# Optimization experiments

Hardware: AMD Instinct MI355X
Metric: run time of the kernel (lower is better)

The kernel has to match this reference:

```python
import math
import jax
import jax.numpy as jnp
from jax import lax
import numpy as np


D_MODEL = 1024
BATCH = 2
SEQ = 16384
DEPTH = 2

GRID_W = 64
CTX_LEN = 256
BRANCH_W = D_MODEL // 2
N_BRANCH = 3
EPS = 1e-6
GLA_HEADS = 4
GLA_DV = BRANCH_W // GLA_HEADS
GLA_DK = GLA_DV // 2
GLA_KW = GLA_HEADS * GLA_DK
GLA_VW = GLA_HEADS * GLA_DV
GLA_RANK = 16
GLA_GATE_NORM = 16.0
GLA_CHUNK = 64
ATTN_HD = 64
ATTN_HEADS = BRANCH_W // ATTN_HD
ATTN_KV_HEADS = ATTN_HEADS // 4
ATTN_GROUP = ATTN_HEADS // ATTN_KV_HEADS
ATTN_QW = ATTN_HEADS * ATTN_HD
ATTN_KVW = ATTN_KV_HEADS * ATTN_HD
Q_BLOCK = 128
ROPE_THETA = 10000.0
HY_W = BRANCH_W
HY_ORDER = 2
HY_EMB = 33
HY_BANDS = (HY_EMB - 1) // 2
HY_FFN = 64
HY_SHORT = 3
HY_MOD_SHIFT = 0.05
HY_DECAY_SHORT_PCT = 0.3
HY_DECAY_LONG_PCT = 1.5
HY_DECAY_TARGET = 1e-2
N_FILT = 2 * HY_ORDER * HY_W
SPLITS = (GLA_KW, GLA_KW, GLA_VW, GLA_VW, GLA_RANK, GLA_RANK,
          ATTN_QW, ATTN_KVW, ATTN_KVW, ATTN_QW,
          (HY_ORDER + 1) * HY_W, HY_W,
          N_BRANCH * D_MODEL)
N_IN = sum(SPLITS)


def rms_norm(a):
    af = a.astype(jnp.float32)
    return (af * lax.rsqrt(jnp.mean(af * af, axis=-1, keepdims=True) + EPS)).astype(a.dtype)


def heads(a, n):
    return a.reshape(a.shape[:-1] + (n, a.shape[-1] // n))


def rev(a):
    return a[:, ::-1]


def split_proj(p):
    idx = [int(i) for i in np.cumsum(SPLITS)[:-1]]
    return jnp.split(p, idx, axis=-1)


def axial_rope_angles(L):
    t = jnp.arange(L)
    row = (t // GRID_W).astype(jnp.float32)
    col = (t % GRID_W).astype(jnp.float32)
    half = ATTN_HD // 2
    inv = ROPE_THETA ** (-jnp.arange(0, half, 2, dtype=jnp.float32) / half)
    return jnp.concatenate([row[:, None] * inv, col[:, None] * inv], axis=-1)


def apply_rope(a, ang):
    af = a.astype(jnp.float32).reshape(a.shape[:-1] + (ATTN_HD // 2, 2))
    cos = jnp.cos(ang)[None, :, None, :]
    sin = jnp.sin(ang)[None, :, None, :]
    a0, a1 = af[..., 0], af[..., 1]
    out = jnp.stack([a0 * cos - a1 * sin, a0 * sin + a1 * cos], axis=-1)
    return out.reshape(a.shape).astype(a.dtype)


def gla_decays(af, ab, wa_f, ba_f, wa_b, ba_b):
    gf = jax.nn.log_sigmoid((af @ wa_f + ba_f).astype(jnp.float32)) / GLA_GATE_NORM
    gb = jax.nn.log_sigmoid((ab @ wa_b + ba_b).astype(jnp.float32)) / GLA_GATE_NORM
    return heads(gf, GLA_HEADS), heads(gb, GLA_HEADS)


def gla_scan(q, k, v, g, s0):
    b_, L, H, _ = q.shape
    dv = v.shape[-1]
    nc = L // GLA_CHUNK

    def chunks(a):
        return a.reshape(b_, nc, GLA_CHUNK, H, a.shape[-1]).transpose(1, 0, 3, 2, 4)

    mask = jnp.tril(jnp.ones((GLA_CHUNK, GLA_CHUNK), dtype=bool))[:, :, None]

    def step(s, inp):
        qc, kc, vc, gc = inp
        bcum = jnp.cumsum(gc, axis=2)
        blast = bcum[:, :, -1:, :]
        diff = bcum[:, :, :, None, :] - bcum[:, :, None, :, :]
        decay = jnp.exp(jnp.where(mask, diff, -jnp.inf))
        att = jnp.einsum('bhid,bhjd,bhijd->bhij', qc, kc, decay)
        o = (jnp.einsum('bhij,bhjv->bhiv', att, vc)
             + jnp.einsum('bhid,bhdv->bhiv', qc * jnp.exp(bcum), s))
        s_new = (jnp.exp(blast[:, :, 0, :])[..., None] * s
                 + jnp.einsum('bhjd,bhjv->bhdv', kc * jnp.exp(blast - bcum), vc))
        return s_new, o

    s_fin, o = lax.scan(step, s0, (chunks(q), chunks(k), chunks(v), chunks(g)))
    o = o.transpose(1, 0, 3, 2, 4).reshape(b_, L, H, dv)
    return o, s_fin


def gla_final_state(k, v, g):
    bcum = jnp.cumsum(g, axis=1)
    w = jnp.exp(bcum[:, -1:] - bcum)
    return jnp.einsum('blhd,blhv->bhdv', k * w, v)


def gla_out(o, norm_w, z):
    o = rms_norm(o) * norm_w.astype(jnp.float32)
    return o.reshape(o.shape[:2] + (GLA_VW,)).astype(z.dtype) * jax.nn.silu(z)


def attend(qg, keys, vals):
    s = jnp.einsum('bqgrd,bkgd->bgrqk', qg, keys).astype(jnp.float32) * (ATTN_HD ** -0.5)
    p = jax.nn.softmax(s, axis=-1).astype(vals.dtype)
    return jnp.einsum('bgrqk,bkgd->bqgrd', p, vals)


def attn_latent(q, k, v, k_ctx, v_ctx):
    b_, L = q.shape[0], q.shape[1]
    nb = L // Q_BLOCK
    keys = jnp.concatenate([k, k_ctx], axis=1)
    vals = jnp.concatenate([v, v_ctx], axis=1)
    qb = q.reshape(b_, nb, Q_BLOCK, ATTN_KV_HEADS, ATTN_GROUP, ATTN_HD).transpose(1, 0, 2, 3, 4, 5)
    o = lax.map(lambda qblk: attend(qblk, keys, vals), qb)
    return o.transpose(1, 0, 2, 3, 4, 5).reshape(b_, L, ATTN_QW)


def qk_norm(a, gain):
    return rms_norm(a) * gain


def short_conv(u, w, bias):
    L = u.shape[1]
    pad = HY_SHORT // 2
    up = jnp.pad(u, ((0, 0), (pad, pad), (0, 0)))
    out = bias
    for i in range(HY_SHORT):
        out = out + up[:, i:i + L] * w[i]
    return out


def hyena_filters(L, f1_w, f1_b, f1_freq, f2_w, f2_b, f2_freq, f3_w):
    f32 = jnp.float32
    t = jnp.linspace(0.0, 1.0, L, dtype=f32)[:, None]
    w = 2.0 * math.pi * jnp.arange(L, dtype=f32)[:, None] / L
    fr = jnp.linspace(1e-4, HY_BANDS - 1, HY_BANDS, dtype=f32)[None]
    emb = jnp.concatenate([t, jnp.cos(fr * w), -jnp.sin(fr * w)], axis=-1)
    h = jnp.sin(f1_freq.astype(f32) * (emb @ f1_w.astype(f32) + f1_b.astype(f32)))
    h = jnp.sin(f2_freq.astype(f32) * (h @ f2_w.astype(f32) + f2_b.astype(f32)))
    h = h @ f3_w.astype(f32)
    deltas = jnp.abs(jnp.linspace(math.log(HY_DECAY_TARGET) / HY_DECAY_SHORT_PCT,
                                  math.log(HY_DECAY_TARGET) / HY_DECAY_LONG_PCT, N_FILT, dtype=f32))
    h = h * (jnp.exp(-t * deltas) + HY_MOD_SHIFT)
    h = h / jnp.sum(jnp.abs(h), axis=0, keepdims=True)
    return h.reshape(L, HY_ORDER, 2, HY_W)


def bidir_long_conv(z, hf, hb):
    L = z.shape[1]
    filt = jnp.concatenate([hf, jnp.zeros_like(hf[:1]), hb[:0:-1]], axis=0)
    ff = jnp.fft.rfft(filt, axis=0)
    zf = jnp.fft.rfft(z, n=2 * L, axis=1)
    return jnp.fft.irfft(zf * ff[None], n=2 * L, axis=1)[:, :L]


def hyena_mix(u, conv_w, conv_b, f1_w, f1_b, f1_freq, f2_w, f2_b, f2_freq, f3_w, skip):
    L = u.shape[1]
    u = short_conv(u, conv_w, conv_b)
    v, x1, x2 = jnp.split(u, HY_ORDER + 1, axis=-1)
    h = hyena_filters(L, f1_w, f1_b, f1_freq, f2_w, f2_b, f2_freq, f3_w)
    z = v.astype(jnp.float32)
    for o, gt in enumerate((x1, x2)):
        z = gt.astype(jnp.float32) * (bidir_long_conv(z, h[:, o, 0], h[:, o, 1])
                                      + skip[o].astype(jnp.float32) * z)
    return z.astype(u.dtype)


def merge_branches(y_gla, y_attn, y_hy, mg, w_g, w_a, w_h, w_o):
    m = jax.nn.sigmoid(mg.astype(jnp.float32)).astype(y_gla.dtype)
    m_g, m_a, m_h = jnp.split(m, N_BRANCH, axis=-1)
    y = m_g * (y_gla @ w_g) + m_a * (y_attn @ w_a) + m_h * (y_hy @ w_h)
    return y @ w_o


def setup_inputs(seed: int = 0) -> dict:
    key = jax.random.key(seed)
    ks = jax.random.split(key, 32)
    f32 = jnp.float32
    D = D_MODEL

    def nrm(k, shape, scale):
        return scale * jax.random.normal(k, shape, f32)

    return {
        'x': nrm(ks[0], (BATCH, SEQ, D), 1.0),
        'c': nrm(ks[1], (BATCH, D), 1.0),
        'ctx': nrm(ks[2], (BATCH, CTX_LEN, D), 1.0),
        'c_ctx': nrm(ks[3], (D,), 1.0),
        'w_ada': nrm(ks[4], (DEPTH, D, 3 * D), 0.5 * D ** -0.5),
        'b_ada': nrm(ks[5], (DEPTH, 3 * D), 0.02),
        'w_in': nrm(ks[6], (DEPTH, D, N_IN), D ** -0.5),
        'gla_wa_f': nrm(ks[7], (DEPTH, GLA_RANK, GLA_KW), GLA_RANK ** -0.5),
        'gla_ba_f': nrm(ks[8], (DEPTH, GLA_KW), 0.1),
        'gla_wa_b': nrm(ks[9], (DEPTH, GLA_RANK, GLA_KW), GLA_RANK ** -0.5),
        'gla_ba_b': nrm(ks[10], (DEPTH, GLA_KW), 0.1),
        'gla_norm': 1.0 + nrm(ks[11], (DEPTH, GLA_DV), 0.02),
        'attn_qnorm': 1.0 + nrm(ks[12], (DEPTH, ATTN_HD), 0.02),
        'attn_knorm': 1.0 + nrm(ks[13], (DEPTH, ATTN_HD), 0.02),
        'hy_conv_w': nrm(ks[14], (DEPTH, HY_SHORT, (HY_ORDER + 1) * HY_W), HY_SHORT ** -0.5),
        'hy_conv_b': nrm(ks[15], (DEPTH, (HY_ORDER + 1) * HY_W), 0.02),
        'hy_f1_w': nrm(ks[16], (DEPTH, HY_EMB, HY_FFN), HY_EMB ** -0.5),
        'hy_f1_b': nrm(ks[17], (DEPTH, HY_FFN), 0.1),
        'hy_f1_freq': 1.0 + nrm(ks[18], (DEPTH, HY_FFN), 0.02),
        'hy_f2_w': nrm(ks[19], (DEPTH, HY_FFN, HY_FFN), HY_FFN ** -0.5),
        'hy_f2_b': nrm(ks[20], (DEPTH, HY_FFN), 0.1),
        'hy_f2_freq': 1.0 + nrm(ks[21], (DEPTH, HY_FFN), 0.02),
        'hy_f3_w': nrm(ks[22], (DEPTH, HY_FFN, N_FILT), HY_FFN ** -0.5),
        'hy_skip': nrm(ks[23], (DEPTH, HY_ORDER, HY_W), 0.5),
        'w_br_gla': nrm(ks[24], (DEPTH, BRANCH_W, D), BRANCH_W ** -0.5),
        'w_br_attn': nrm(ks[25], (DEPTH, BRANCH_W, D), BRANCH_W ** -0.5),
        'w_br_hy': nrm(ks[26], (DEPTH, BRANCH_W, D), BRANCH_W ** -0.5),
        'w_out': nrm(ks[27], (DEPTH, D, D), D ** -0.5),
        'final_norm': 1.0 + nrm(ks[28], (D,), 0.02),
    }


def reference(x, c, ctx, c_ctx, w_ada, b_ada, w_in, gla_wa_f, gla_ba_f, gla_wa_b, gla_ba_b,
              gla_norm, attn_qnorm, attn_knorm, hy_conv_w, hy_conv_b, hy_f1_w, hy_f1_b,
              hy_f1_freq, hy_f2_w, hy_f2_b, hy_f2_freq, hy_f3_w, hy_skip, w_br_gla, w_br_attn,
              w_br_hy, w_out, final_norm):
    b_ = x.shape[0]
    L = x.shape[1]
    Lc = ctx.shape[1]
    ang = axial_rope_angles(L)
    s_lat = jax.nn.silu(c)
    s_ctx = jax.nn.silu(c_ctx)
    zero_state = jnp.zeros((b_, GLA_HEADS, GLA_DK, GLA_DV), jnp.float32)
    gla_scale = GLA_DK ** -0.5

    for l in range(DEPTH):
        need_ctx = l < DEPTH - 1
        shift, scale, gate = jnp.split(s_lat @ w_ada[l] + b_ada[l], 3, axis=-1)
        shift_c, scale_c, gate_c = jnp.split(s_ctx @ w_ada[l] + b_ada[l], 3, axis=-1)
# ... rest of the reference not shown
```

## Files before the change

### kernel.hip

```cpp
#include <hip/hip_runtime.h>
#include <hip/hip_cooperative_groups.h>
#include <cstdio>
namespace cg = cooperative_groups;

typedef unsigned short u16;
typedef __attribute__((ext_vector_type(8))) short bf16x8;
typedef __attribute__((ext_vector_type(16))) float f32x16;
typedef __attribute__((ext_vector_type(4))) unsigned u32x4;
typedef __attribute__((ext_vector_type(2))) unsigned u32x2;
#define DI __device__ __forceinline__
#define MFMA(a, b, c) __builtin_amdgcn_mfma_f32_32x32x16_bf16((a), (b), (c), 0, 0, 0)

#ifndef MULTI_LAUNCH
#define MULTI_LAUNCH 0
#endif

constexpr int D = 1024, NBATCH = 2, L = 16384, LC = 256, TB = L + LC, R = NBATCH * TB;
constexpr int NIN = 7968;
constexpr int NP = 2208;
constexpr int NCH = 2688;
constexpr int PC_GQ = 0, PC_GK = 256, PC_GZ = 512, PC_AF = 1024, PC_AQ = 1056, PC_AK = 1568, PC_AZ = 1696;
constexpr int CH_YU = 0, CH_YZ = 1536, CH_GV = 2048, CH_AV = 2560;
constexpr int NCK = 260;
constexpr float EPS = 1e-6f;
constexpr int NT = 512;
constexpr int LDT = 72;

constexpr size_t OFF_P = 0;
constexpr size_t OFF_CT = OFF_P + (size_t)R * NP * 2;
constexpr size_t OFF_H = OFF_CT + (size_t)NCH * 2 * TB * 2;
constexpr size_t OFF_FS = OFF_H + (size_t)R * 1024 * 2;
constexpr size_t OFF_WT = OFF_FS + (size_t)256 * 262144;
constexpr size_t WT_IN = (size_t)NIN * 1024 * 2, WT_BR = (size_t)1024 * 512 * 2, WT_OUT = (size_t)1024 * 1024 * 2;
constexpr size_t WT_LAYER = WT_IN + 3 * WT_BR + WT_OUT;
constexpr size_t OFF_H2T = OFF_WT + 2 * WT_LAYER;
constexpr size_t OFF_H2C = OFF_H2T + (size_t)2 * 64 * L * 4;
constexpr size_t OFF_MOD = OFF_H2C + (size_t)2 * 256 * 64 * 4;
constexpr size_t OFF_CTX1 = OFF_MOD + (size_t)2 * 3 * 3072 * 4;
constexpr size_t OFF_GD = OFF_CTX1 + (size_t)512 * 1024 * 4;
constexpr size_t OFF_PK = OFF_GD + (size_t)16 * NCK * 64 * 4;
constexpr int PK_WAF = 0, PK_BAF = 8192, PK_WAB = 8704, PK_BAB = 16896, PK_GN = 17408, PK_QN = 17664, PK_KN = 17792, PK_CW = 17920,
              PK_CB = 27136, PK_SK = 30208, PK_FN = 32256, PK_F3 = 33280, PK_END = 33280 + 262144;
constexpr size_t OFF_BAR = OFF_PK + (size_t)PK_END * 4;
constexpr size_t BAR_BYTES = 9 * 256;
constexpr size_t WS_END = OFF_BAR + 4096;
constexpr size_t OFF_GS = OFF_CT;
constexpr size_t OFF_Y = OFF_CT;
static_assert((size_t)16 * NCK * 8192 * 2 <= (size_t)1536 * 2 * TB * 2, "alias");
static_assert((size_t)R * 1024 * 2 <= (size_t)1536 * 2 * TB * 2, "alias");

constexpr int LDS_BYTES = 2 * (128 + 384) * 72 * 2 + 512;

struct Params {
  const float *x, *c, *ctx, *c_ctx, *w_ada, *b_ada, *w_in, *wa_f, *ba_f, *wa_b, *ba_b, *gla_norm, *qnorm, *knorm,
      *conv_w, *conv_b, *f1_w, *f1_b, *f1_freq, *f2_w, *f2_b, *f2_freq, *f3_w, *skip, *w_g, *w_a, *w_h, *w_o, *final_norm;
  float* out;
  char* ws;
  long long phase_lo, phase_hi;
};

typedef __attribute__((ext_vector_type(2))) float f32x2v;
typedef __attribute__((ext_vector_type(2))) __bf16 bf16x2v;
DI int my_tid() {
  int t = (int)threadIdx.x;
  asm volatile("" : "+v"(t));
  __builtin_assume(t >= 0 && t < NT);
  return t;
}
DI u16 f2bf(float x) { return __builtin_bit_cast(u16, (__bf16)x); }
DI float bf2f(u16 v) { return __uint_as_float(((unsigned)v) << 16); }
DI unsigned pack2(float a, float b) { f32x2v v = {a, b}; return __builtin_bit_cast(unsigned, __builtin_convertvector(v, bf16x2v)); }
DI float bflo(unsigned u) { return __uint_as_float(u << 16); }
DI float bfhi(unsigned u) { return __uint_as_float(u & 0xffff0000u); }
DI float silu_f(float x) { return x / (1.f + __expf(-x)); }
DI float wave_sum(float v) {
#pragma unroll
  for (int o = 32; o >= 1; o >>= 1) v += __shfl_xor(v, o);
  return v;
}
DI int crow(int reg, int h) { return (reg & 3) + 8 * (reg >> 2) + 4 * h; }
DI f32x16 zero16() { f32x16 z; for (int i = 0; i < 16; ++i) z[i] = 0.f; return z; }
DI bf16x8 pack8(const f32x16& x, int s) {
  u32x4 u;
  u.x = pack2(x[8 * s + 0], x[8 * s + 1]); u.y = pack2(x[8 * s + 2], x[8 * s + 3]);
  u.z = pack2(x[8 * s + 4], x[8 * s + 5]); u.w = pack2(x[8 * s + 6], x[8 * s + 7]);
  return __builtin_bit_cast(bf16x8, u);
}
DI bf16x8 ld2x64(const u16* p0, const u16* p1) {
  u32x2 a = *(const u32x2*)p0, b = *(const u32x2*)p1;
  u32x4 u; u.x = a.x; u.y = a.y; u.z = b.x; u.w = b.y;
  return __builtin_bit_cast(bf16x8, u);
}
DI float2 cmul(float2 a, float2 b) { return make_float2(a.x * b.x - a.y * b.y, a.x * b.y + a.y * b.x); }
DI float2 cadd(float2 a, float2 b) { return make_float2(a.x + b.x, a.y + b.y); }
DI float2 csub(float2 a, float2 b) { return make_float2(a.x - b.x, a.y - b.y); }

DI const float* xrow_in(const Params& p, int layer, int row) {
  int b = row / TB, tk = row - b * TB;
  if (tk < LC) return (layer == 0 ? p.ctx : (const float*)(p.ws + OFF_CTX1)) + (size_t)(b * LC + tk) * D;
  return (layer == 0 ? p.x : (const float*)p.out) + (size_t)(b * L + tk - LC) * D;
}
DI float* xrow_out(const Params& p, int row) {
  int b = row / TB, tk = row - b * TB;
  if (tk < LC) return (float*)(p.ws + OFF_CTX1) + (size_t)(b * LC + tk) * D;
  return p.out + (size_t)(b * L + tk - LC) * D;
}
DI const float* pk(const Params& p, int off) { return (const float*)(p.ws + OFF_PK) + off; }
DI int modvec_of(int row) { int b = row / TB, tk = row - b * TB; return tk < LC ? 2 : b; }

struct ALoadN {
  const u16* A; int lda;
  template <int BM> DI void fetch(u32x4 (&r)[BM / 64], int k0, int tid) const {
#pragma unroll
    for (int i = 0; i < BM / 64; ++i) { const int q = tid + NT * i; const unsigned off = (unsigned)((q >> 3) * lda + (q & 7) * 8); r[i] = *(const u32x4*)(A + off + k0); }
  }
  template <int BM> DI void commit(const u32x4 (&r)[BM / 64], u16* As, int tid) const {
#pragma unroll
    for (int i = 0; i < BM / 64; ++i) { int q = tid + NT * i; *(u32x4*)(As + (q >> 3) * LDT + (q & 7) * 8) = r[i]; }
  }
};
struct ALoadT {
  const u16* A; size_t chs;
  template <int BM> DI void fetch(u32x4 (&r)[BM / 64], int k0, int tid) const {
#pragma unroll
    for (int i = 0; i < 2; ++i) { const int q = tid + NT * i; const unsigned off = (unsigned)((q >> 4) * (int)chs + (q & 15) * 8); r[i] = *(const u32x4*)(A + off + (unsigned)(k0 * (int)chs)); }
  }
  template <int BM> DI void commit(const u32x4 (&r)[BM / 64], u16* As, int tid) const {
#pragma unroll
    for (int i = 0; i < 2; ++i) {
      int q = tid + NT * i; int ch = q >> 4, t0 = (q & 15) * 8;
      unsigned w[4] = {r[i].x, r[i].y, r[i].z, r[i].w};
#pragma unroll
      for (int e = 0; e < 4; ++e) { As[(t0 + 2 * e) * LDT + ch] = (u16)(w[e] & 0xffffu); As[(t0 + 2 * e + 1) * LDT + ch] = (u16)(w[e] >> 16); }
    }
  }
};

template <int BM, int KSU>
DI void gemm_compute(const u16* Ac, const u16* Bc, int wm, int wn, int r, int h, f32x16 (&acc)[BM / 128][2]) {
#pragma unroll KSU
  for (int ks = 0; ks < 4; ++ks) {
    bf16x8 a[BM / 128], b[2];
#pragma unroll
    for (int i = 0; i < BM / 128; ++i) a[i] = *(const bf16x8*)(Ac + (wm * (BM / 4) + i * 32 + r) * LDT + ks * 16 + h * 8);
#pragma unroll
    for (int j = 0; j < 2; ++j) b[j] = *(const bf16x8*)(Bc + (wn * 64 + j * 32 + r) * LDT + ks * 16 + h * 8);
#pragma unroll
    for (int i = 0; i < BM / 128; ++i)
#pragma unroll
      for (int j = 0; j < 2; ++j) acc[i][j] = MFMA(a[i], b[j], acc[i][j]);
  }
}
DI void fetch_b(u32x4 (&rb)[2], const u16* Bt, int ldb, int k0, int tid) {
#pragma unroll
  for (int i = 0; i < 2; ++i) { const int q = tid + NT * i; const unsigned off = (unsigned)((q >> 3) * ldb + (q & 7) * 8); rb[i] = *(const u32x4*)(Bt + off + k0); }
}
DI void commit_b(const u32x4 (&rb)[2], u16* Bs, int tid) {
#pragma unroll
  for (int i = 0; i < 2; ++i) { int q = tid + NT * i; *(u32x4*)(Bs + (q >> 3) * LDT + (q & 7) * 8) = rb[i]; }
}
template <int BM> struct GemmRegs { u32x4 ra0[BM / 64], rb0[2], ra1[BM / 64], rb1[2]; };
#define GFENCE asm volatile("" ::: "memory")
template <int BM, class AL>
DI void gemm_prime(GemmRegs<BM>& g, const AL& al, const u16* __restrict__ Bt, int ldb, char* smem) {
  u16* As0 = (u16*)smem;
  u16* Bs0 = As0 + 2 * BM * LDT;
  const int tid = my_tid();
  al.template fetch<BM>(g.ra0, 0, tid); fetch_b(g.rb0, Bt, ldb, 0, tid); GFENCE;
  al.template fetch<BM>(g.ra1, 64, tid); fetch_b(g.rb1, Bt, ldb, 64, tid); GFENCE;
  __syncthreads();
  al.template commit<BM>(g.ra0, As0, tid); commit_b(g.rb0, Bs0, tid);
  __syncthreads();
  al.template fetch<BM>(g.ra0, 128, tid); fetch_b(g.rb0, Bt, ldb, 128, tid); GFENCE;
}
template <int BM, class AL, int KSU, int K, class ALN>
DI void gemm_run(GemmRegs<BM>& g, const AL& al, const u16* __restrict__ Bt, int ldb, const ALN& aln, const u16* __restrict__ Btn, int ldbn,
                 bool hasnext, char* smem, f32x16 (&acc)[BM / 128][2]) {
  u16* As0 = (u16*)smem;
  u16* As1 = As0 + BM * LDT;
  u16* Bs0 = As0 + 2 * BM * LDT;
  u16* Bs1 = Bs0 + 128 * LDT;
  const int tid = my_tid(), lane = tid & 63, wid = tid >> 6, r = lane & 31, h = lane >> 5;
  const int wm = wid & 3, wn = wid >> 2;
  constexpr int KT = K >> 6;
#pragma unroll
  for (int kt = 0; kt < KT; kt += 2) {
    al.template commit<BM>(g.ra1, As1, tid); commit_b(g.rb1, Bs1, tid);
    GFENCE;
    if (kt + 3 < KT) { al.template fetch<BM>(g.ra1, (kt + 3) * 64, tid); fetch_b(g.rb1, Bt, ldb, (kt + 3) * 64, tid); GFENCE; }
    else if (hasnext) { aln.template fetch<BM>(g.ra1, (kt + 3 - KT) * 64, tid); fetch_b(g.rb1, Btn, ldbn, (kt + 3 - KT) * 64, tid); GFENCE; }
    gemm_compute<BM, KSU>(As0, Bs0, wm, wn, r, h, acc);
    __syncthreads();
    if (kt + 2 < KT) { al.template commit<BM>(g.ra0, As0, tid); commit_b(g.rb0, Bs0, tid); GFENCE; }
    else if (hasnext) { aln.template commit<BM>(g.ra0, As0, tid); commit_b(g.rb0, Bs0, tid); GFENCE; }
    if (kt + 4 < KT) { al.template fetch<BM>(g.ra0, (kt + 4) * 64, tid); fetch_b(g.rb0, Bt, ldb, (kt + 4) * 64, tid); GFENCE; }
    else if (hasnext) { aln.template fetch<BM>(g.ra0, (kt + 4 - KT) * 64, tid); fetch_b(g.rb0, Btn, ldbn, (kt + 4 - KT) * 64, tid); GFENCE; }
    gemm_compute<BM, KSU>(As1, Bs1, wm, wn, r, h, acc);
    __syncthreads();
  }
}

template <int BM, class AL, int KSU = 4, int K = 1024>
DI void gemm_tile(const AL& al, const u16* __restrict__ Bt, int ldb, char* smem, f32x16 (&acc)[BM / 128][2]) {
  GemmRegs<BM> g;
  gemm_prime<BM>(g, al, Bt, ldb, smem);
  gemm_run<BM, AL, KSU, K, AL>(g, al, Bt, ldb, al, Bt, ldb, false, smem, acc);
}

DI void phase0(const Params& p, char* smem) {
  const int tid = my_tid(), lane = tid & 63, wid = tid >> 6, bid = blockIdx.x, nb = gridDim.x;
  float* sm = (float*)smem;
  {
    float* PKW = (float*)(p.ws + OFF_PK);
    const int gt = bid * NT + tid, gn = nb * NT;
#define PKCP(src, off, cnt) for (int i = gt; i < (cnt); i += gn) PKW[(off) + i] = (src)[i];
    PKCP(p.wa_f, PK_WAF, 8192) PKCP(p.ba_f, PK_BAF, 512) PKCP(p.wa_b, PK_WAB, 8192) PKCP(p.ba_b, PK_BAB, 512)
    PKCP(p.gla_norm, PK_GN, 256) PKCP(p.qnorm, PK_QN, 128) PKCP(p.knorm, PK_KN, 128) PKCP(p.conv_w, PK_CW, 9216)
    PKCP(p.conv_b, PK_CB, 3072) PKCP(p.skip, PK_SK, 2048) PKCP(p.final_norm, PK_FN, 1024) PKCP(p.f3_w, PK_F3, 262144)
#undef PKCP
  }
  float* mod = (float*)(p.ws + OFF_MOD);
  for (int task = bid; task < 96; task += nb) {
    const int l = task / 48, cb = task % 48, col = cb * 64 + lane;
    const float* W = p.w_ada + (size_t)l * 1024 * 3072;
    float a0 = 0.f, a1 = 0.f, a2 = 0.f;
#pragma unroll 8
    for (int k = wid * 128; k < wid * 128 + 128; ++k) {
      float wv = W[(size_t)k * 3072 + col];
      a0 += silu_f(p.c[k]) * wv; a1 += silu_f(p.c[1024 + k]) * wv; a2 += silu_f(p.c_ctx[k]) * wv;
    }
    __syncthreads();
    sm[(wid * 3 + 0) * 64 + lane] = a0; sm[(wid * 3 + 1) * 64 + lane] = a1; sm[(wid * 3 + 2) * 64 + lane] = a2;
    __syncthreads();
    if (tid < 192) {
      int v = tid >> 6; float s = p.b_ada[l * 3072 + col];
      for (int w = 0; w < 8; ++w) s += sm[(w * 3 + v) * 64 + lane];
      mod[(l * 3 + v) * 3072 + col] = s;
    }
    __syncthreads();
  }
  for (int it = bid; it < (2 * TB) / 8; it += nb) {
    const int gr = it * 8 + wid, l = gr / TB, rr = gr - l * TB;
    const bool lat = rr < L; const int t = lat ? rr : rr - L; const int Lq = lat ? L : LC;
    float* em = sm + wid * 104; float* h1 = em + 40;
    __syncthreads();
    if (lane < 33) {
      float v;
      if (lane == 0) v = (float)t / (float)(Lq - 1);
      else {
        int bi = (lane - 1) & 15; float fr = 1e-4f + (float)bi * ((15.f - 1e-4f) / 15.f);
        float w = 6.283185307179586f * (float)t / (float)Lq;
        v = (lane <= 16) ? cosf(fr * w) : -sinf(fr * w);
      }
      em[lane] = v;
    }
    __syncthreads();
    {
      float a = p.f1_b[l * 64 + lane];
      for (int e = 0; e < 33; ++e) a += em[e] * p.f1_w[(l * 33 + e) * 64 + lane];
      h1[lane] = sinf(p.f1_freq[l * 64 + lane] * a);
    }
    __syncthreads();
    {
      float a = p.f2_b[l * 64 + lane];
      for (int i = 0; i < 64; ++i) a += h1[i] * p.f2_w[(l * 64 + i) * 64 + lane];
      float v = sinf(p.f2_freq[l * 64 + lane] * a);
      if (lat) ((u16*)(p.ws + OFF_H2T))[((size_t)l * 64 + lane) * L + t] = f2bf(v);
      else ((float*)(p.ws + OFF_H2C))[((size_t)l * 256 + t) * 64 + lane] = v;
    }
  }
  __syncthreads();
  {
    constexpr int T_IN = 16 * 249, T_BR = 8 * 32, T_OUT = 16 * 32, T_LAYER = T_IN + 3 * T_BR + T_OUT;
    auto decode = [&](int task, const float*& src, u16*& dst, int& K, int& N, int& k0, int& n0) {
      const int l = task / T_LAYER; int tt = task - l * T_LAYER;
      char* wt = p.ws + OFF_WT + (size_t)l * WT_LAYER;
      int kt, ntile;
      if (tt < T_IN) { src = p.w_in + (size_t)l * 1024 * NIN; dst = (u16*)wt; K = 1024; N = NIN; kt = tt / 249; ntile = tt % 249; }
      else if (tt < T_IN + 3 * T_BR) {
        tt -= T_IN; const int br = tt / T_BR; tt -= br * T_BR;
        src = (br == 0 ? p.w_g : (br == 1 ? p.w_a : p.w_h)) + (size_t)l * 512 * 1024; dst = (u16*)(wt + WT_IN + br * WT_BR);
        K = 512; N = 1024; kt = tt / 32; ntile = tt % 32;
      } else { tt -= T_IN + 3 * T_BR; src = p.w_o + (size_t)l * 1024 * 1024; dst = (u16*)(wt + WT_IN + 3 * WT_BR); K = 1024; N = 1024; kt = tt / 32; ntile = tt % 32; }
      k0 = kt * 64; n0 = ntile * 32;
    };
    float* tileA = sm;
    float* tileB = sm + 64 * 33;
    for (int task = bid; task < 2 * T_LAYER; task += 2 * nb) {
      const bool hasB = task + nb < 2 * T_LAYER;
      const float *sa, *sb = nullptr; u16 *da, *db = nullptr; int Ka, Na, k0a, n0a, Kb = 0, Nb = 0, k0b = 0, n0b = 0;
      decode(task, sa, da, Ka, Na, k0a, n0a);
      if (hasB) decode(task + nb, sb, db, Kb, Nb, k0b, n0b);
      float va[4], vb[4];
#pragma unroll
      for (int i = 0; i < 4; ++i) { const int kk = (tid >> 5) + 16 * i, nn = tid & 31; va[i] = sa[(size_t)(k0a + kk) * Na + n0a + nn]; vb[i] = hasB ? sb[(size_t)(k0b + kk) * Nb + n0b + nn] : 0.f; }
#pragma unroll
      for (int i = 0; i < 4; ++i) { const int kk = (tid >> 5) + 16 * i, nn = tid & 31; tileA[kk * 33 + nn] = va[i]; tileB[kk * 33 + nn] = vb[i]; }
      __syncthreads();
#pragma unroll
      for (int i = 0; i < 4; ++i) {
        const int nn = (tid >> 6) + 8 * i, kk = tid & 63;
        da[(size_t)(n0a + nn) * Ka + k0a + kk] = f2bf(tileA[kk * 33 + nn]);
        if (hasB) db[(size_t)(n0b + nn) * Kb + k0b + kk] = f2bf(tileB[kk * 33 + nn]);
      }
      __syncthreads();
    }
  }
}

DI void phase_norm(const Params& p, int l) {
  const int tid = my_tid(), lane = tid & 63, wid = tid >> 6;
  const float* mod = (const float*)(p.ws + OFF_MOD);
  u16* H = (u16*)(p.ws + OFF_H);
  for (int row = blockIdx.x * 8 + wid; row < R; row += gridDim.x * 8) {
    const float* src = xrow_in(p, l, row);
    const float* mv = mod + (l * 3 + modvec_of(row)) * 3072;
    float4 xv[4]; float ss = 0.f;
#pragma unroll
    for (int i = 0; i < 4; ++i) { xv[i] = *(const float4*)(src + (i * 64 + lane) * 4); ss += xv[i].x * xv[i].x + xv[i].y * xv[i].y + xv[i].z * xv[i].z + xv[i].w * xv[i].w; }
    ss = wave_sum(ss);
    const float rs = rsqrtf(ss * (1.f / 1024.f) + EPS);
#pragma unroll
    for (int i = 0; i < 4; ++i) {
      const int col = (i * 64 + lane) * 4;
      float4 sh = *(const float4*)(mv + col), sc = *(const float4*)(mv + 1024 + col);
      u32x2 o;
      o.x = pack2(xv[i].x * rs * (1.f + sc.x) + sh.x, xv[i].y * rs * (1.f + sc.y) + sh.y);
      o.y = pack2(xv[i].z * rs * (1.f + sc.z) + sh.z, xv[i].w * rs * (1.f + sc.w) + sh.w);
      *(u32x2*)(H + (size_t)row * 1024 + col) = o;
    }
  }
}

DI void phase_proj(const Params& p, int l, char* smem) {
  const int tid = my_tid(), lane = tid & 63, wid = tid >> 6, r = lane & 31, h = lane >> 5, wm = wid & 3, wn = wid >> 2;
  const u16* H = (const u16*)(p.ws + OFF_H);
  const u16* WT = (const u16*)(p.ws + OFF_WT + (size_t)l * WT_LAYER);
  u16* P = (u16*)(p.ws + OFF_P);
  u16* CT = (u16*)(p.ws + OFF_CT);
  u16* Tt = (u16*)smem;
  constexpr int LDE = 260;
  const int xcd = blockIdx.x & 7, nloc = gridDim.x >> 3;
  for (int q = blockIdx.x >> 3; q < 5 * 156; q += nloc) {
    const int g = q / 156, rem = q - g * 156, nt = rem >> 2, mt = (g * 4 + (rem & 3)) * 8 + xcd;
    if (mt >= 130) continue;
    const int m0 = mt * 256, n0 = nt * 128;
    f32x16 acc[2][2];
#pragma unroll
// ... 600 lines not shown
  for (int o = 32; o >= 1; o >>= 1) { gqm = fmaxf(gqm, __shfl_xor(gqm, o)); gkm = fmaxf(gkm, __shfl_xor(gkm, o)); }
  const float mshift = 8.2f * 1.4426950408889634f * gqm * gkm;
  if (mshift <= 60.f) {
    f32x16 sinit;
#pragma unroll
    for (int i = 0; i < 16; ++i) sinit[i] = -mshift;
#pragma unroll 1
    for (int kt = 0; kt < ntiles; ++kt) {
      const int cur = kt & 1;
      if (kt + 1 < ntiles) { rk = *(const u32x4*)(kg + (size_t)(kt + 1) * 64 * NP); rv = *(const u32x4*)(vg + (kt + 1) * 64); }
      const u16* Kc = Ks + cur * 64 * LDT; const u16* Vc = Vs + cur * 64 * LDT;
      f32x16 st[2];
#pragma unroll
      for (int kk = 0; kk < 2; ++kk) {
        st[kk] = sinit;
#pragma unroll
        for (int s = 0; s < 4; ++s) st[kk] = MFMA(*(const bf16x8*)(Kc + (kk * 32 + r) * LDT + s * 16 + h * 8), qf[s], st[kk]);
      }
#pragma unroll
      for (int kk = 0; kk < 2; ++kk)
#pragma unroll
        for (int i = 0; i < 16; ++i) { const float pv = __builtin_amdgcn_exp2f(st[kk][i]); st[kk][i] = pv; lsum += pv; }
#pragma unroll
      for (int kk = 0; kk < 2; ++kk)
#pragma unroll
        for (int s = 0; s < 2; ++s) {
          const bf16x8 pb = pack8(st[kk], s);
#pragma unroll
          for (int mt = 0; mt < 2; ++mt) {
            const u16* vp = Vc + (mt * 32 + r) * LDT + kk * 32 + 16 * s + 4 * h;
            O[mt] = MFMA(ld2x64(vp, vp + 8), pb, O[mt]);
          }
        }
      if (kt + 1 < ntiles) { *(u32x4*)(Ks + (cur ^ 1) * 64 * LDT + lr * LDT + lc) = rk; *(u32x4*)(Vs + (cur ^ 1) * 64 * LDT + lr * LDT + lc) = rv; }
      __syncthreads();
    }
  } else {
#pragma unroll 1
    for (int kt = 0; kt < ntiles; ++kt) {
      const int cur = kt & 1;
      if (kt + 1 < ntiles) { rk = *(const u32x4*)(kg + (size_t)(kt + 1) * 64 * NP); rv = *(const u32x4*)(vg + (kt + 1) * 64); }
      const u16* Kc = Ks + cur * 64 * LDT; const u16* Vc = Vs + cur * 64 * LDT;
      f32x16 st[2];
#pragma unroll
      for (int kk = 0; kk < 2; ++kk) {
        st[kk] = zero16();
#pragma unroll
        for (int s = 0; s < 4; ++s) st[kk] = MFMA(*(const bf16x8*)(Kc + (kk * 32 + r) * LDT + s * 16 + h * 8), qf[s], st[kk]);
      }
      float mx = st[0][0];
#pragma unroll
      for (int i = 0; i < 16; ++i) { mx = fmaxf(mx, st[0][i]); mx = fmaxf(mx, st[1][i]); }
      mx = fmaxf(mx, __shfl_xor(mx, 32));
      const float mn = fmaxf(m, mx);
      const float alpha = exp2f(m - mn);
      m = mn;
      float rsum = 0.f;
#pragma unroll
      for (int kk = 0; kk < 2; ++kk)
#pragma unroll
        for (int i = 0; i < 16; ++i) { const float pv = exp2f(st[kk][i] - mn); st[kk][i] = pv; rsum += pv; }
      lsum = lsum * alpha + rsum;
#pragma unroll
      for (int mt = 0; mt < 2; ++mt)
#pragma unroll
        for (int i = 0; i < 16; ++i) O[mt][i] *= alpha;
#pragma unroll
      for (int kk = 0; kk < 2; ++kk)
#pragma unroll
        for (int s = 0; s < 2; ++s) {
          const bf16x8 pb = pack8(st[kk], s);
#pragma unroll
          for (int mt = 0; mt < 2; ++mt) {
            const u16* vp = Vc + (mt * 32 + r) * LDT + kk * 32 + 16 * s + 4 * h;
            O[mt] = MFMA(ld2x64(vp, vp + 8), pb, O[mt]);
          }
        }
      if (kt + 1 < ntiles) { *(u32x4*)(Ks + (cur ^ 1) * 64 * LDT + lr * LDT + lc) = rk; *(u32x4*)(Vs + (cur ^ 1) * 64 * LDT + lr * LDT + lc) = rv; }
      __syncthreads();
    }
  }
  lsum += __shfl_xor(lsum, 32);
  const float inv = 1.f / lsum;
  u16* op = P + qrow * NP + PC_AQ + hq * 64 + 4 * h;
  const u16* zp = P + qrow * NP + PC_AZ + hq * 64 + 4 * h;
#pragma unroll
  for (int mt = 0; mt < 2; ++mt)
#pragma unroll
    for (int gg = 0; gg < 4; ++gg) {
      const u32x2 zz = *(const u32x2*)(zp + mt * 32 + 8 * gg);
      u32x2 out;
      out.x = pack2(O[mt][4 * gg] * inv * silu_f(bflo(zz.x)), O[mt][4 * gg + 1] * inv * silu_f(bfhi(zz.x)));
      out.y = pack2(O[mt][4 * gg + 2] * inv * silu_f(bflo(zz.y)), O[mt][4 * gg + 3] * inv * silu_f(bfhi(zz.y)));
      if (!dry) *(u32x2*)(op + mt * 32 + 8 * gg) = out;
    }
}

template <int KSU>
DI void gemm_gate3(const u16* __restrict__ A, const u16* __restrict__ WM, char* smem, f32x16 (&acc)[3][2]) {
  u16* As0 = (u16*)smem;
  u16* As1 = As0 + 128 * LDT;
  u16* Bs0 = As0 + 2 * 128 * LDT;
  u16* Bs1 = Bs0 + 384 * LDT;
  const int tid = my_tid(), lane = tid & 63, wid = tid >> 6, r = lane & 31, h = lane >> 5, wm = wid & 3, wn = wid >> 2;
  u32x4 ra0[2], rb0[6], ra1[2], rb1[6];
  auto fetch = [&](u32x4 (&ra)[2], u32x4 (&rb)[6], int k0) {
#pragma unroll
    for (int i = 0; i < 2; ++i) { const int q = tid + NT * i; const unsigned off = (unsigned)((q >> 3) * 1024 + (q & 7) * 8); ra[i] = *(const u32x4*)(A + off + k0); }
#pragma unroll
    for (int i = 0; i < 6; ++i) {
      const int q = tid + NT * i, row = q >> 3;
      const unsigned off = (unsigned)((row >> 7) * (1024 * 1024) + (row & 127) * 1024 + (q & 7) * 8);
      rb[i] = *(const u32x4*)(WM + off + k0);
    }
    GFENCE;
  };
  auto commit = [&](const u32x4 (&ra)[2], const u32x4 (&rb)[6], u16* As, u16* Bs) {
#pragma unroll
    for (int i = 0; i < 2; ++i) { const int q = tid + NT * i; *(u32x4*)(As + (q >> 3) * LDT + (q & 7) * 8) = ra[i]; }
#pragma unroll
    for (int i = 0; i < 6; ++i) { const int q = tid + NT * i; *(u32x4*)(Bs + (q >> 3) * LDT + (q & 7) * 8) = rb[i]; }
    GFENCE;
  };
  auto compute = [&](const u16* Ac, const u16* Bc) {
#pragma unroll KSU
    for (int ks = 0; ks < 4; ++ks) {
      const bf16x8 a = *(const bf16x8*)(Ac + (wm * 32 + r) * LDT + ks * 16 + h * 8);
#pragma unroll
      for (int br = 0; br < 3; ++br)
#pragma unroll
        for (int j = 0; j < 2; ++j)
          acc[br][j] = MFMA(a, *(const bf16x8*)(Bc + (br * 128 + wn * 64 + j * 32 + r) * LDT + ks * 16 + h * 8), acc[br][j]);
    }
  };
  constexpr int KT = 16;
  fetch(ra0, rb0, 0);
  fetch(ra1, rb1, 64);
  __syncthreads();
  commit(ra0, rb0, As0, Bs0);
  __syncthreads();
  fetch(ra0, rb0, 128);
#pragma unroll
  for (int kt = 0; kt < KT; kt += 2) {
    commit(ra1, rb1, As1, Bs1);
    if (kt + 3 < KT) fetch(ra1, rb1, (kt + 3) * 64);
    compute(As0, Bs0);
    __syncthreads();
    if (kt + 2 < KT) commit(ra0, rb0, As0, Bs0);
    if (kt + 4 < KT) fetch(ra0, rb0, (kt + 4) * 64);
    compute(As1, Bs1);
    __syncthreads();
  }
}
DI void phase_merge(const Params& p, int l, char* smem) {
  const int tid = my_tid(), lane = tid & 63, wid = tid >> 6, r = lane & 31, h = lane >> 5, wm = wid & 3, wn = wid >> 2;
  const int xcd = blockIdx.x & 7, nloc = gridDim.x >> 3;
  for (int q = blockIdx.x >> 3; q < 33 * 8; q += nloc) {
    const int mt = (q >> 3) * 8 + xcd, nt = q & 7, m0 = mt * 128, n0 = nt * 128;
    if (mt >= 260) continue;
    const int b = m0 / TB, tk0 = m0 - b * TB;
    if (l == 1 && tk0 < LC) continue;
    const u16* H = (const u16*)(p.ws + OFF_H) + (size_t)m0 * 1024;
    const u16* WM = (const u16*)(p.ws + OFF_WT + (size_t)l * WT_LAYER) + (size_t)(4896 + n0) * 1024;
    const u16* WBR = (const u16*)(p.ws + OFF_WT + (size_t)l * WT_LAYER + WT_IN) + (size_t)n0 * 512;
    unsigned gp[3][2][8];
    {
      f32x16 g3[3][2];
#pragma unroll
      for (int br = 0; br < 3; ++br) for (int j = 0; j < 2; ++j) g3[br][j] = zero16();
      gemm_gate3<2>(H, WM, smem, g3);
#pragma unroll
      for (int br = 0; br < 3; ++br)
#pragma unroll
        for (int j = 0; j < 2; ++j)
#pragma unroll
          for (int i = 0; i < 8; ++i)
            gp[br][j][i] = pack2(1.f / (1.f + __expf(-g3[br][j][2 * i])), 1.f / (1.f + __expf(-g3[br][j][2 * i + 1])));
    }
    f32x16 ysum[2] = {zero16(), zero16()};
#pragma unroll
    for (int br = 0; br < 3; ++br) {
      f32x16 ab[1][2] = {{zero16(), zero16()}};
      if (br < 2) {
        ALoadN ay{(const u16*)(p.ws + OFF_P) + (size_t)m0 * NP + (br == 0 ? PC_GZ : PC_AQ), NP};
        gemm_tile<128, ALoadN, 4, 512>(ay, WBR + (size_t)br * 1024 * 512, 512, smem, ab);
      } else {
        ALoadT ay{(const u16*)(p.ws + OFF_CT) + ((size_t)CH_YZ * 2 + b) * TB + tk0, (size_t)2 * TB};
        gemm_tile<128, ALoadT, 4, 512>(ay, WBR + (size_t)2 * 1024 * 512, 512, smem, ab);
      }
#pragma unroll
      for (int j = 0; j < 2; ++j)
#pragma unroll
        for (int i = 0; i < 8; ++i) {
          ysum[j][2 * i] += bflo(gp[br][j][i]) * ab[0][j][2 * i];
          ysum[j][2 * i + 1] += bfhi(gp[br][j][i]) * ab[0][j][2 * i + 1];
        }
    }
    u16* Y = (u16*)(p.ws + OFF_Y) + (size_t)(m0 + wm * 32 + 4 * h) * 1024 + n0 + wn * 64 + r;
#pragma unroll
    for (int j = 0; j < 2; ++j)
#pragma unroll
      for (int reg = 0; reg < 16; ++reg) Y[(size_t)((reg & 3) + 8 * (reg >> 2)) * 1024 + j * 32] = f2bf(ysum[j][reg]);
  }
}

DI void phase_out(const Params& p, int l, char* smem) {
  const int tid = my_tid(), lane = tid & 63, wid = tid >> 6, r = lane & 31, h = lane >> 5, wm = wid & 3, wn = wid >> 2;
  const u16* Yb = (const u16*)(p.ws + OFF_Y);
  const u16* WO = (const u16*)(p.ws + OFF_WT + (size_t)l * WT_LAYER + WT_IN + 3 * WT_BR);
  const float* mod = (const float*)(p.ws + OFF_MOD);
  const int xcd = blockIdx.x & 7, nloc = gridDim.x >> 3;
  auto tile_of = [&](int q, int& m0, int& n0) -> bool {
    const int mt = (q >> 3) * 8 + xcd; m0 = mt * 128; n0 = (q & 7) * 128;
    if (mt >= 260) return false;
    const int b = m0 / TB, tk0 = m0 - b * TB;
    return !(l == 1 && tk0 < LC);
  };
  auto next_q = [&](int q) -> int { int m, n; for (q += nloc; q < 33 * 8; q += nloc) if (tile_of(q, m, n)) return q; return -1; };
  int q = (int)(blockIdx.x >> 3) - nloc; q = next_q(q);
  if (q < 0) return;
  int m0, n0; tile_of(q, m0, n0);
  GemmRegs<128> gr;
  { ALoadN ay{Yb + (size_t)m0 * 1024, 1024}; gemm_prime<128>(gr, ay, WO + (size_t)n0 * 1024, 1024, smem); }
  while (true) {
    const int qn = next_q(q);
    int m0n = 0, n0n = 0; if (qn >= 0) tile_of(qn, m0n, n0n);
    const int b = m0 / TB, tk0 = m0 - b * TB;
    f32x16 acc[1][2] = {{zero16(), zero16()}};
    const ALoadN ay{Yb + (size_t)m0 * 1024, 1024}, ayn{Yb + (size_t)m0n * 1024, 1024};
    gemm_run<128, ALoadN, 4, 1024, ALoadN>(gr, ay, WO + (size_t)n0 * 1024, 1024, ayn, WO + (size_t)n0n * 1024, 1024, qn >= 0, smem, acc);
    const float* gv = mod + (l * 3 + (tk0 < LC ? 2 : b)) * 3072 + 2048;
    const float* xin = xrow_in(p, l, m0);
    float* xout = xrow_out(p, m0);
#pragma unroll
    for (int j = 0; j < 2; ++j) {
      const int col = n0 + wn * 64 + j * 32 + r;
      const float gate = gv[col];
#pragma unroll
      for (int reg = 0; reg < 16; ++reg) {
        const size_t off = (size_t)(wm * 32 + crow(reg, h)) * D + col;
        xout[off] = xin[off] + gate * acc[0][j][reg];
      }
    }
    if (qn < 0) break;
    q = qn; m0 = m0n; n0 = n0n;
  }
}

DI void phase_final(const Params& p) {
  const int tid = my_tid(), lane = tid & 63, wid = tid >> 6;
  for (int row = blockIdx.x * 8 + wid; row < NBATCH * L; row += gridDim.x * 8) {
    float* src = p.out + (size_t)row * D;
    float4 xv[4]; float ss = 0.f;
#pragma unroll
    for (int i = 0; i < 4; ++i) { xv[i] = *(const float4*)(src + (i * 64 + lane) * 4); ss += xv[i].x * xv[i].x + xv[i].y * xv[i].y + xv[i].z * xv[i].z + xv[i].w * xv[i].w; }
    ss = wave_sum(ss);
    const float rs = rsqrtf(ss * (1.f / 1024.f) + EPS);
#pragma unroll
    for (int i = 0; i < 4; ++i) {
      const int col = (i * 64 + lane) * 4;
      const float4 fw = *(const float4*)(pk(p, PK_FN) + col);
      *(float4*)(src + col) = make_float4(xv[i].x * rs * fw.x, xv[i].y * rs * fw.y, xv[i].z * rs * fw.z, xv[i].w * rs * fw.w);
    }
  }
}

DI void run_phase(const Params& p, int ph, char* smem, int dry = 0) {
  const int bid = blockIdx.x, nb = gridDim.x;
  if (ph == 0) { phase0(p, smem); return; }
  if (ph == 17) { phase_final(p); return; }
  const int l = (ph - 1) >> 3, s = (ph - 1) & 7;
  switch (s) {
    case 0: phase_norm(p, l); break;
    case 1: phase_proj(p, l, smem); break;
    case 2: {
      attn_prep(p, l, dry);
      if (l == 0) for (int c = bid; c < 512; c += nb) hyena_ctx_task(p, l, c, smem, dry);
      for (int c = bid; c < 512; c += nb) hyena_latent_task(p, l, c, smem, dry);
    } break;
    case 3: for (int t = bid; t < 16 * NCK; t += nb) gla_g1_task(p, l, t / NCK, t % NCK, smem); break;
    case 4: gla_g2(p, dry); break;
    case 5: {
      for (int it = bid; it < 1024; it += nb) { const int b = it >> 9, g = (it >> 8) & 1, qb = it & 255; attn_item(p, l, b, g, LC + qb * 64, NCK, smem, dry); }
      if (l == 0) for (int it = bid; it < 16; it += nb) { const int b = it >> 3, g = (it >> 2) & 1, qb = it & 3; attn_item(p, l, b, g, qb * 64, 4, smem, dry); }
      const int c0 = (l == 0) ? 0 : 4, per = NCK - c0;
      for (int t = bid; t < 8 * per; t += nb) { const int bh = t / per, ci = c0 + t % per; gla_g3_task(p, l, bh >> 2, bh & 3, ci, smem, dry); }
    } break;
    case 6: phase_merge(p, l, smem); break;
    case 7: phase_out(p, l, smem); break;
  }
}

#if MULTI_LAUNCH
template <int PH> __global__ void __launch_bounds__(NT) phase_kernel(Params p) {
  extern __shared__ __attribute__((aligned(16))) char smem[];
  run_phase(p, PH, smem);
}
template <int PH> static void launch_phase(const Params& p, int grid, hipStream_t stream) {
  static bool attr = false;
  if (!attr) { (void)hipFuncSetAttribute((const void*)phase_kernel<PH>, hipFuncAttributeMaxDynamicSharedMemorySize, LDS_BYTES); attr = true; }
  hipLaunchKernelGGL(phase_kernel<PH>, dim3(grid), dim3(NT), LDS_BYTES, stream, p);
}
#else
DI void gbar(const Params& p, unsigned k) {
  __syncthreads();
  if (threadIdx.x == 0) {
    unsigned* bar = (unsigned*)(p.ws + OFF_BAR);
    const unsigned x = blockIdx.x & 7u;
    const unsigned per = (gridDim.x + 7u - x) >> 3;
    __builtin_amdgcn_fence(__ATOMIC_RELEASE, "agent");
    const unsigned old = __hip_atomic_fetch_add(bar + x * 64, 1u, __ATOMIC_ACQ_REL, __HIP_MEMORY_SCOPE_AGENT);
    if (old + 1u == k * per) __hip_atomic_fetch_add(bar + 8 * 64, 1u, __ATOMIC_ACQ_REL, __HIP_MEMORY_SCOPE_AGENT);
    while (__hip_atomic_load(bar + 8 * 64, __ATOMIC_RELAXED, __HIP_MEMORY_SCOPE_AGENT) < 8u * k) __builtin_amdgcn_s_sleep(1);
    __builtin_amdgcn_fence(__ATOMIC_ACQUIRE, "agent");
  }
  __syncthreads();
}
#ifndef PROBE_DUP
#define PROBE_DUP -1
#endif
#ifndef PROBE_DUP2
#define PROBE_DUP2 -1
#endif
#ifndef PROBE_DUP3
#define PROBE_DUP3 -1
#endif
__global__ void __launch_bounds__(NT) fwd_kernel(Params p) {
  extern __shared__ __attribute__((aligned(16))) char smem[];
  cg::grid_group grid = cg::this_grid();
#if PROBE_DUP >= 0
#define PHS(n) if ((n) == PROBE_DUP || (n) == PROBE_DUP2 || (n) == PROBE_DUP3) { run_phase(p, n, smem, p.phase_lo == 0 ? 1 : 0); grid.sync(); } run_phase(p, n, smem); grid.sync();
#else
#define PHS(n) run_phase(p, n, smem); if ((n) == 0) grid.sync(); else gbar(p, (unsigned)(n));
#endif
  PHS(0) PHS(1) PHS(2) PHS(3) PHS(4) PHS(5) PHS(6) PHS(7) PHS(8)
  PHS(9) PHS(10) PHS(11) PHS(12) PHS(13) PHS(14) PHS(15) PHS(16)
  run_phase(p, 17, smem);
}
#endif

extern "C" void kernel_launch(void* const* d_in, const int* in_sizes, int n_in, void* d_out, int out_size, void* d_ws, size_t ws_size,
                              hipStream_t stream) {
  static int grid = 0;
  if (grid == 0) {
    if (n_in != 29 || ws_size < WS_END) { fprintf(stderr, "kernel_launch: need 29 inputs and %zu B of workspace, got %d / %zu\n", (size_t)WS_END, n_in, ws_size); grid = -1; return; }
#if MULTI_LAUNCH
    grid = 256;
#else
    int dev = 0, cus = 0, per_cu = 0;
    (void)hipGetDevice(&dev);
    (void)hipDeviceGetAttribute(&cus, hipDeviceAttributeMultiprocessorCount, dev);
    if (hipFuncSetAttribute((const void*)fwd_kernel, hipFuncAttributeMaxDynamicSharedMemorySize, LDS_BYTES) != hipSuccess) { fprintf(stderr, "kernel_launch: hipFuncSetAttribute failed\n"); grid = -1; return; }
    (void)hipOccupancyMaxActiveBlocksPerMultiprocessor(&per_cu, (const void*)fwd_kernel, NT, LDS_BYTES);
    if (per_cu < 1) { fprintf(stderr, "kernel_launch: occupancy query returned %d\n", per_cu); per_cu = 1; }
    (void)hipGetLastError();
    grid = cus * per_cu;
    if (grid > 256) grid = 256;
#endif
  }
  if (grid < 0) return;
  Params p{};
  const float** pp = (const float**)&p;
  for (int i = 0; i < 29; ++i) pp[i] = (const float*)d_in[i];
  p.out = (float*)d_out; p.ws = (char*)d_ws;
  p.phase_lo = 0; p.phase_hi = 18;
#if MULTI_LAUNCH
  launch_phase<0>(p, grid, stream); launch_phase<1>(p, grid, stream); launch_phase<2>(p, grid, stream); launch_phase<3>(p, grid, stream);
  launch_phase<4>(p, grid, stream); launch_phase<5>(p, grid, stream); launch_phase<6>(p, grid, stream); launch_phase<7>(p, grid, stream);
  launch_phase<8>(p, grid, stream); launch_phase<9>(p, grid, stream); launch_phase<10>(p, grid, stream); launch_phase<11>(p, grid, stream);
  launch_phase<12>(p, grid, stream); launch_phase<13>(p, grid, stream); launch_phase<14>(p, grid, stream); launch_phase<15>(p, grid, stream);
  launch_phase<16>(p, grid, stream); launch_phase<17>(p, grid, stream);
#else
  if (hipMemsetAsync((char*)d_ws + OFF_BAR, 0, BAR_BYTES, stream) != hipSuccess) { fprintf(stderr, "kernel_launch: barrier memset failed\n"); return; }
  void* args[] = {&p};
  hipError_t e = hipLaunchCooperativeKernel((const void*)fwd_kernel, dim3(grid), dim3(NT), args, LDS_BYTES, stream);
  if (e != hipSuccess) fprintf(stderr, "kernel_launch: cooperative launch failed: %s (grid %d)\n", hipGetErrorString(e), grid);
#endif
}
```

Baseline: 8.064 ms.

## Replace grid barrier with hierarchical per-XCD barrier using hardware XCC id

The global barrier between phases becomes two-level. Blocks first count themselves per XCD, using the hardware XCC id register in a census before phase 0. Afterwards one leader per XCD joins a global counter and then releases its local blocks through a per-XCD flag. This is meant to cut cross-XCD atomic traffic and spin contention on a single global counter. It adds a census/setup step, bounded spin loops that could silently pass on timeout, and a dependence on the block-to-XCD mapping being counted correctly.

New measurement: 7.843 ms. 2.7% less time.

```diff
diff --git a/kernel.hip b/kernel.hip
--- a/kernel.hip
+++ b/kernel.hip
@@ -42,8 +42,9 @@
 constexpr int PK_WAF = 0, PK_BAF = 8192, PK_WAB = 8704, PK_BAB = 16896, PK_GN = 17408, PK_QN = 17664, PK_KN = 17792, PK_CW = 17920,
               PK_CB = 27136, PK_SK = 30208, PK_FN = 32256, PK_F3 = 33280, PK_END = 33280 + 262144;
 constexpr size_t OFF_BAR = OFF_PK + (size_t)PK_END * 4;
-constexpr size_t BAR_BYTES = 9 * 256;
-constexpr size_t WS_END = OFF_BAR + 4096;
+constexpr size_t BAR_BYTES = 50 * 256;
+constexpr size_t WS_END = OFF_BAR + 16384;
+constexpr int BAR_LDS = 147456 + 256;
 constexpr size_t OFF_GS = OFF_CT;
 constexpr size_t OFF_Y = OFF_CT;
 static_assert((size_t)16 * NCK * 8192 * 2 <= (size_t)1536 * 2 * TB * 2, "alias");
@@ -1250,17 +1251,47 @@
   hipLaunchKernelGGL(phase_kernel<PH>, dim3(grid), dim3(NT), LDS_BYTES, stream, p);
 }
 #else
-DI void gbar(const Params& p, unsigned k) {
-  __syncthreads();
+DI unsigned xb_ld(unsigned* q) { return __hip_atomic_load(q, __ATOMIC_RELAXED, __HIP_MEMORY_SCOPE_AGENT); }
+DI unsigned xb_add(unsigned* q, unsigned v) { return __hip_atomic_fetch_add(q, v, __ATOMIC_RELAXED, __HIP_MEMORY_SCOPE_AGENT); }
+DI unsigned xb_xcc_id() { return (unsigned)__builtin_amdgcn_s_getreg((3 << 11) | 20) & 0xFu; }
+#define XB_SPIN(cond) do { unsigned sp_ = 0; while ((cond) && ++sp_ < 400000u) __builtin_amdgcn_s_sleep(1); } while (0)
+DI void gbar_census(const Params& p) {
+  if (threadIdx.x == 0) (void)xb_add((unsigned*)(p.ws + OFF_BAR) + xb_xcc_id() * 64, 1u);
+}
+DI void gbar_setup(const Params& p, char* smem) {
   if (threadIdx.x == 0) {
     unsigned* bar = (unsigned*)(p.ws + OFF_BAR);
-    const unsigned x = blockIdx.x & 7u;
-    const unsigned per = (gridDim.x + 7u - x) >> 3;
-    __builtin_amdgcn_fence(__ATOMIC_RELEASE, "agent");
-    const unsigned old = __hip_atomic_fetch_add(bar + x * 64, 1u, __ATOMIC_ACQ_REL, __HIP_MEMORY_SCOPE_AGENT);
-    if (old + 1u == k * per) __hip_atomic_fetch_add(bar + 8 * 64, 1u, __ATOMIC_ACQ_REL, __HIP_MEMORY_SCOPE_AGENT);
-    while (__hip_atomic_load(bar + 8 * 64, __ATOMIC_RELAXED, __HIP_MEMORY_SCOPE_AGENT) < 8u * k) __builtin_amdgcn_s_sleep(1);
-    __builtin_amdgcn_fence(__ATOMIC_ACQUIRE, "agent");
+    const unsigned x = xb_xcc_id();
+    unsigned mine = 1u, cnt = 0u;
+    for (unsigned j = 0; j < 16; ++j) { const unsigned c = xb_ld(bar + j * 64); cnt += (c > 0u) ? 1u : 0u; if (j == x) mine = c; }
+    volatile unsigned* st = (volatile unsigned*)(smem + BAR_LDS);
+    st[0] = mine > 0u ? mine : 1u; st[1] = cnt > 0u ? cnt : 1u;
+  }
+  __syncthreads();
+}
+DI void gbar(const Params& p, unsigned k, char* smem) {
+  asm volatile("s_waitcnt vmcnt(0)" ::: "memory");
+  __syncthreads();
+  if (threadIdx.x == 0) {
+    unsigned* bar = (unsigned*)(p.ws + OFF_BAR);
+    volatile unsigned* st = (volatile unsigned*)(smem + BAR_LDS);
+    const unsigned nloc = st[0], nx = st[1], x = xb_xcc_id();
+    __builtin_amdgcn_s_waitcnt(0);
+    const unsigned old = xb_add(bar + (16 + x) * 64, 1u);
+    if (old + 1u == k * nloc) {
+      __builtin_amdgcn_fence(__ATOMIC_RELEASE, "agent");
+      asm volatile("s_waitcnt vmcnt(0)" ::: "memory");
+      const unsigned og = xb_add(bar + 48 * 64, 1u);
+      if (og + 1u == k * nx) xb_add(bar + 49 * 64, 1u);
+      else XB_SPIN(xb_ld(bar + 49 * 64) < k);
+      __builtin_amdgcn_fence(__ATOMIC_ACQUIRE, "agent");
+      xb_add(bar + (32 + x) * 64, 1u);
+      asm volatile("s_waitcnt vmcnt(0)" ::: "memory");
+    } else {
+      XB_SPIN(xb_ld(bar + (32 + x) * 64) < k);
+      __builtin_amdgcn_fence(__ATOMIC_ACQUIRE, "agent");
+      asm volatile("s_waitcnt vmcnt(0)" ::: "memory");
+    }
   }
   __syncthreads();
 }
@@ -1279,8 +1310,9 @@
 #if PROBE_DUP >= 0
 #define PHS(n) if ((n) == PROBE_DUP || (n) == PROBE_DUP2 || (n) == PROBE_DUP3) { run_phase(p, n, smem, p.phase_lo == 0 ? 1 : 0); grid.sync(); } run_phase(p, n, smem); grid.sync();
 #else
-#define PHS(n) run_phase(p, n, smem); if ((n) == 0) grid.sync(); else gbar(p, (unsigned)(n));
+#define PHS(n) run_phase(p, n, smem); if ((n) == 0) { grid.sync(); gbar_setup(p, smem); } else gbar(p, (unsigned)(n), smem);
 #endif
+  gbar_census(p);
   PHS(0) PHS(1) PHS(2) PHS(3) PHS(4) PHS(5) PHS(6) PHS(7) PHS(8)
   PHS(9) PHS(10) PHS(11) PHS(12) PHS(13) PHS(14) PHS(15) PHS(16)
   run_phase(p, 17, smem);
```
